# Performance work log

Hardware: AMD Instinct MI355X
Metric: run time of the kernel (lower is better)

Reference implementation:

```python
import math
import jax, jax.numpy as jnp
from jax import lax

D_MODEL = 1024
BATCH = 2
SEQ = 16384
DEPTH = 1
DEC_BATCH = 32
DEC_SEQ = 2048

ATT_HEADS = 8
ATT_HEAD_DIM = 64
ATT_WIDTH = ATT_HEADS * ATT_HEAD_DIM
DILATED_PATTERNS = ((128, 1), (512, 4), (2048, 16))
ATT_BLOCK = 64
NEG_INF = -1e30
DN_HEADS = 4
DN_HEAD_DIM = 128
DN_WIDTH = DN_HEADS * DN_HEAD_DIM
DN_CONV = 5
DN_CHUNK = 64
MIX_WIDTH = ATT_WIDTH + DN_WIDTH
IN_COLS = 3 * ATT_WIDTH + 4 * DN_WIDTH + 4 * DN_HEADS
FFN_DIM = 2816
FFN_CONV = 3
ROPE_THETA = 10000.0
NORM_EPS = 1e-6


def _rms_norm(x, gain):
    xf = x.astype(jnp.float32)
    y = xf * lax.rsqrt(jnp.mean(xf * xf, axis=-1, keepdims=True) + NORM_EPS)
    return (y * gain.astype(jnp.float32)).astype(x.dtype)


def _l2_norm(x):
    return x * lax.rsqrt(jnp.sum(x * x, axis=-1, keepdims=True) + NORM_EPS)


def _dwconv_centered(x, w):
    k_width = w.shape[0]
    pad = k_width // 2
    length = x.shape[1]
    xp = jnp.pad(x, ((0, 0), (pad, pad), (0, 0)))
    out = xp[:, 0:length] * w[0]
    for j in range(1, k_width):
        out = out + xp[:, j:j + length] * w[j]
    return out


def _rotary(x):
    length, dh = x.shape[1], x.shape[-1]
    half = dh // 2
    inv_freq = 1.0 / (ROPE_THETA ** (jnp.arange(half, dtype=jnp.float32) * 2.0 / dh))
    ang = jnp.arange(length, dtype=jnp.float32)[:, None] * inv_freq[None, :]
    cos = jnp.cos(ang)[None, :, None, :]
    sin = jnp.sin(ang)[None, :, None, :]
    x1, x2 = x[..., :half], x[..., half:]
    return jnp.concatenate([x1 * cos - x2 * sin, x2 * cos + x1 * sin], axis=-1)


def _band_attention(q, k, v, radius):
    n, length, h, dh = q.shape
    blk = ATT_BLOCK
    nn = -(-radius // blk)
    nb = -(-length // blk)
    lp = nb * blk
    qp = jnp.pad(q, ((0, 0), (0, lp - length), (0, 0), (0, 0))).reshape(n, nb, blk, h, dh)
    pad_kv = ((0, 0), (nn * blk, lp - length + nn * blk), (0, 0), (0, 0))
    kp = jnp.pad(k, pad_kv).reshape(n, nb + 2 * nn, blk, h, dh)
    vp = jnp.pad(v, pad_kv).reshape(n, nb + 2 * nn, blk, h, dh)
    kw = jnp.concatenate([kp[:, j:j + nb] for j in range(2 * nn + 1)], axis=2)
    vw = jnp.concatenate([vp[:, j:j + nb] for j in range(2 * nn + 1)], axis=2)
    qpos = jnp.arange(nb)[:, None] * blk + jnp.arange(blk)[None, :]
    kpos = jnp.arange(nb)[:, None] * blk - nn * blk + jnp.arange((2 * nn + 1) * blk)[None, :]
    valid = ((jnp.abs(qpos[:, :, None] - kpos[:, None, :]) <= radius)
             & (kpos[:, None, :] >= 0) & (kpos[:, None, :] < length))
    s = jnp.einsum('nbqhd,nbkhd->nbhqk', qp, kw) * (1.0 / math.sqrt(dh))
    s = jnp.where(valid[None, :, None, :, :], s, NEG_INF)
    m = jnp.max(s, axis=-1)
    p = jnp.exp(s - m[..., None])
    den = jnp.sum(p, axis=-1)
    num = jnp.einsum('nbhqk,nbkhd->nbqhd', p, vw).reshape(n, lp, h, dh)[:, :length]
    m = m.transpose(0, 1, 3, 2).reshape(n, lp, h)[:, :length]
    den = den.transpose(0, 1, 3, 2).reshape(n, lp, h)[:, :length]
    return num, m, den


def _dilated_window(q, k, v, window, dilation):
    b, length, h, dh = q.shape
    ld = length // dilation

    def to_sub(t):
        return t.reshape(b, ld, dilation, h, dh).transpose(0, 2, 1, 3, 4).reshape(b * dilation, ld, h, dh)

    num, m, den = _band_attention(to_sub(q), to_sub(k), to_sub(v), window // (2 * dilation))
    num = num.reshape(b, dilation, ld, h, dh).transpose(0, 2, 1, 3, 4).reshape(b, length, h, dh)
    m = m.reshape(b, dilation, ld, h).transpose(0, 2, 1, 3).reshape(b, length, h)
    den = den.reshape(b, dilation, ld, h).transpose(0, 2, 1, 3).reshape(b, length, h)
    return num, m, den


def _dilated_attention(q, k, v):
    parts = [_dilated_window(q, k, v, w, d) for (w, d) in DILATED_PATTERNS]
    m_all = parts[0][1]
    for part in parts[1:]:
        m_all = jnp.maximum(m_all, part[1])
    scale0 = jnp.exp(parts[0][1] - m_all)
    num = parts[0][0] * scale0[..., None]
    den = parts[0][2] * scale0
    for part in parts[1:]:
        sc = jnp.exp(part[1] - m_all)
        num = num + part[0] * sc[..., None]
        den = den + part[2] * sc
    return num / den[..., None]


def _gated_delta_rule(q, k, v, g, beta):
    b, length, h, dk = q.shape
    dv = v.shape[-1]
    c = DN_CHUNK
    nc = length // c

    def chunks(t):
        return t.reshape(b, nc, c, h, -1).transpose(0, 1, 3, 2, 4)

    q, k, v = chunks(q), chunks(k), chunks(v)
    g = g.reshape(b, nc, c, h).transpose(0, 1, 3, 2)
    beta = beta.reshape(b, nc, c, h).transpose(0, 1, 3, 2)
    gc = jnp.cumsum(g, axis=-1)
    tri = jnp.tril(jnp.ones((c, c), dtype=bool))
    strict = jnp.tril(jnp.ones((c, c), dtype=bool), -1)
    decay = jnp.exp(jnp.where(tri, gc[..., :, None] - gc[..., None, :], -jnp.inf))
    kb = k * beta[..., None]
    lmat = jnp.where(strict, jnp.einsum('bnhid,bnhjd->bnhij', kb, k) * decay, 0.0)
    amat = lmat + jnp.eye(c, dtype=lmat.dtype)
    rhs = jnp.concatenate([v * beta[..., None], kb * jnp.exp(gc)[..., None]], axis=-1)
    sol = lax.linalg.triangular_solve(amat, rhs, left_side=True, lower=True, unit_diagonal=True)
    u, w = sol[..., :dv], sol[..., dv:]
    qk = jnp.einsum('bnhid,bnhjd->bnhij', q, k) * decay
    q_dec = q * jnp.exp(gc)[..., None]
    g_last = gc[..., -1]
    k_dec = k * jnp.exp(g_last[..., None] - gc)[..., None]
    xs = tuple(t.swapaxes(0, 1) for t in (u, w, qk, q_dec, k_dec, g_last))

    def step(state, inp):
        u_c, w_c, qk_c, qd_c, kd_c, gl_c = inp
        v_new = u_c - jnp.einsum('bhcd,bhde->bhce', w_c, state)
        o_c = jnp.einsum('bhcd,bhde->bhce', qd_c, state) + jnp.einsum('bhij,bhje->bhie', qk_c, v_new)
        state = state * jnp.exp(gl_c)[..., None, None] + jnp.einsum('bhcd,bhce->bhde', kd_c, v_new)
        return state, o_c

    s0 = jnp.zeros((b, h, dk, dv), jnp.float32)
    _, o = lax.scan(step, s0, xs)
    return o.transpose(1, 0, 3, 2, 4).reshape(b, length, h, dv)


def _layer(x, norm1, w_in, att_q_norm, att_k_norm, dn_conv_w, dn_a_log, dn_dt_bias, dn_out_norm,
           w_out, norm2, w_up, ffn_conv_w, ffn_conv_b, w_down):
    b, length, _ = x.shape
    f32 = jnp.float32
    n = _rms_norm(x, norm1)
    proj = n @ w_in
    o1 = ATT_WIDTH
    o3 = 3 * ATT_WIDTH
    o4 = o3 + 3 * DN_WIDTH
    o5 = o4 + DN_WIDTH
    o6 = o5 + 2 * DN_HEADS
    att_q, att_k, att_v, dn_qkv, dn_g, dn_b, dn_a = jnp.split(proj, [o1, 2 * o1, o3, o4, o5, o6], axis=-1)

    hs = (b, length, ATT_HEADS, ATT_HEAD_DIM)
    aq = _rotary(_rms_norm(att_q.reshape(hs), att_q_norm).astype(f32))
    ak = _rotary(_rms_norm(att_k.reshape(hs), att_k_norm).astype(f32))
    av = att_v.reshape(hs).astype(f32)
    att_out = _dilated_attention(aq, ak, av).reshape(b, length, ATT_WIDTH).astype(x.dtype)

    qkv = jax.nn.silu(_dwconv_centered(dn_qkv, dn_conv_w).astype(f32))
    dq, dk, dv = jnp.split(qkv, [DN_WIDTH, 2 * DN_WIDTH], axis=-1)
    ds = (b, length, DN_HEADS, DN_HEAD_DIM)
    dq = _l2_norm(dq.reshape(ds)) * (DN_HEAD_DIM ** -0.5)
    dk = _l2_norm(dk.reshape(ds))
    dv = dv.reshape(ds)
    beta = jax.nn.sigmoid(dn_b.astype(f32)).reshape(b, length, 2, DN_HEADS)
    log_decay = -jnp.exp(dn_a_log.astype(f32)) * jax.nn.softplus(
        dn_a.astype(f32).reshape(b, length, 2, DN_HEADS) + dn_dt_bias.astype(f32))
    o_fwd = _gated_delta_rule(dq, dk, dv, log_decay[:, :, 0], beta[:, :, 0])
    flip = lambda t: jnp.flip(t, axis=1)
    o_bwd = flip(_gated_delta_rule(flip(dq), flip(dk), flip(dv), flip(log_decay[:, :, 1]), flip(beta[:, :, 1])))
    o_dn = _rms_norm(o_fwd + o_bwd, dn_out_norm) * jax.nn.silu(dn_g.astype(f32)).reshape(ds)
    dn_out = o_dn.reshape(b, length, DN_WIDTH).astype(x.dtype)

    h = x + jnp.concatenate([att_out, dn_out], axis=-1) @ w_out

    u = _dwconv_centered(_rms_norm(h, norm2) @ w_up, ffn_conv_w) + ffn_conv_b
    gate, up = jnp.split(u, 2, axis=-1)
    return h + (jax.nn.silu(gate) * up) @ w_down


def setup_inputs(seed: int = 0) -> dict:
    key = jax.random.key(seed)
    ks = jax.random.split(key, 20)
    f32 = jnp.float32

    def nrm(k, shape, scale):
        return jax.random.normal(k, shape, f32) * scale

    x_prompt = nrm(ks[0], (BATCH, SEQ, D_MODEL), 1.0)
    x_sample = nrm(ks[1], (DEC_BATCH, DEC_SEQ, D_MODEL), 1.0)
    norm1 = 1.0 + nrm(ks[2], (DEPTH, D_MODEL), 0.02)
    w_in = nrm(ks[3], (DEPTH, D_MODEL, IN_COLS), D_MODEL ** -0.5)
    att_q_norm = 1.0 + nrm(ks[4], (DEPTH, ATT_HEAD_DIM), 0.02)
    att_k_norm = 1.0 + nrm(ks[5], (DEPTH, ATT_HEAD_DIM), 0.02)
    dn_conv_w = nrm(ks[6], (DEPTH, DN_CONV, 3 * DN_WIDTH), DN_CONV ** -0.5)
    dn_a_log = jnp.log(jax.random.uniform(ks[7], (DEPTH, 2, DN_HEADS), f32, 1.0, 16.0))
    dt = jnp.exp(jax.random.uniform(ks[8], (DEPTH, 2, DN_HEADS), f32, math.log(1e-3), math.log(1e-1)))
    dn_dt_bias = dt + jnp.log(-jnp.expm1(-dt))
    dn_out_norm = 1.0 + nrm(ks[9], (DEPTH, DN_HEAD_DIM), 0.02)
    w_out = nrm(ks[10], (DEPTH, MIX_WIDTH, D_MODEL), MIX_WIDTH ** -0.5)
    norm2 = 1.0 + nrm(ks[11], (DEPTH, D_MODEL), 0.02)
    w_up = nrm(ks[12], (DEPTH, D_MODEL, 2 * FFN_DIM), D_MODEL ** -0.5)
    ffn_conv_w = nrm(ks[13], (DEPTH, FFN_CONV, 2 * FFN_DIM), FFN_CONV ** -0.5)
    ffn_conv_b = nrm(ks[14], (DEPTH, 2 * FFN_DIM), 0.02)
    w_down = nrm(ks[15], (DEPTH, FFN_DIM, D_MODEL), FFN_DIM ** -0.5)
    return {'x_prompt': x_prompt, 'x_sample': x_sample, 'norm1': norm1, 'w_in': w_in,
            'att_q_norm': att_q_norm, 'att_k_norm': att_k_norm, 'dn_conv_w': dn_conv_w,
            'dn_a_log': dn_a_log, 'dn_dt_bias': dn_dt_bias, 'dn_out_norm': dn_out_norm,
            'w_out': w_out, 'norm2': norm2, 'w_up': w_up, 'ffn_conv_w': ffn_conv_w,
            'ffn_conv_b': ffn_conv_b, 'w_down': w_down}


def reference(x_prompt, x_sample, norm1, w_in, att_q_norm, att_k_norm, dn_conv_w, dn_a_log,
              dn_dt_bias, dn_out_norm, w_out, norm2, w_up, ffn_conv_w, ffn_conv_b, w_down):
    def trunk(x):
        for l in range(DEPTH):
            x = _layer(x, norm1[l], w_in[l], att_q_norm[l], att_k_norm[l], dn_conv_w[l], dn_a_log[l],
                       dn_dt_bias[l], dn_out_norm[l], w_out[l], norm2[l], w_up[l], ffn_conv_w[l],
                       ffn_conv_b[l], w_down[l])
        return x

    y_prompt = trunk(x_prompt)
    y_sample = trunk(x_sample)
    return (y_prompt, y_sample)
```

## Files before the change

kernel.hip:

```cpp
#include <hip/hip_runtime.h>
#include <hip/hip_cooperative_groups.h>
#include <cstdio>
namespace cg = cooperative_groups;

typedef unsigned short u16;
typedef __attribute__((ext_vector_type(8))) short bf16x8;
typedef __attribute__((ext_vector_type(4))) float f32x4;
typedef __attribute__((ext_vector_type(4))) unsigned u32x4;
typedef __attribute__((ext_vector_type(2))) unsigned u32x2;
typedef __bf16 bf2_t __attribute__((ext_vector_type(2)));
typedef float f2_t __attribute__((ext_vector_type(2)));
#define DI __device__ __forceinline__

constexpr int TG = 32768;
constexpr int NPROJ = 3584;
constexpr size_t MiB = 1u << 20;
constexpr size_t WS_WIN = 0, WS_WOUT = 7 * MiB, WS_WUP = 9 * MiB, WS_WDOWN = 20 * MiB;
constexpr size_t WS_GATES = 27 * MiB, WS_LSE = 29 * MiB, WS_ROWSQ = 32 * MiB, WS_EGL = 34 * MiB;
constexpr size_t WS_NBUF = 35 * MiB;
constexpr size_t WS_PROJ = 99 * MiB;
constexpr size_t WS_HB = WS_PROJ, WS_ACT = WS_PROJ + 64 * MiB;
constexpr size_t WS_DNP = 339 * MiB, WS_ATTP = 435 * MiB, WS_DNOP = 531 * MiB, WS_OF = 819 * MiB;
constexpr int DNOP_BYTES = 73728;
constexpr int OP_WN = 0, OP_QD = 16384, OP_QK = 32768, OP_KDT = 40960, OP_UT = 57344;
constexpr int LDS_BYTES = 163840;
#ifndef PROBE_MASK
#define PROBE_MASK 0
#endif
#define REP(bit) for (int rep_ = 0; rep_ < (((PROBE_MASK) >> (bit)) & 1) + 1; ++rep_)

struct Params {
  const float *xp, *xs, *norm1, *w_in, *qn, *kn, *dn_conv_w, *a_log, *dt_bias, *out_norm, *w_out, *norm2, *w_up, *ffn_cw, *ffn_cb, *w_down;
  float* out; unsigned char* ws;
};

DI float bf2f(unsigned v) { return __uint_as_float(v << 16); }
DI float bflo(unsigned v) { return __uint_as_float(v << 16); }
DI float bfhi(unsigned v) { return __uint_as_float(v & 0xffff0000u); }
DI unsigned pk2(float lo, float hi) { f2_t v = {lo, hi}; bf2_t r = __builtin_convertvector(v, bf2_t); return __builtin_bit_cast(unsigned, r); }
DI u16 f2bf(float x) { return (u16)(pk2(x, 0.f) & 0xffffu); }
DI int opaque_tid() { int t = threadIdx.x; asm volatile("" : "+v"(t)); return t; }
DI float wave_sum(float v) {
#pragma unroll
  for (int o = 32; o > 0; o >>= 1) v += __shfl_xor(v, o);
  return v;
}
DI f32x4 mfma16(bf16x8 a, bf16x8 b, f32x4 c) { return __builtin_amdgcn_mfma_f32_16x16x32_bf16(a, b, c, 0, 0, 0); }
#define LAS __attribute__((address_space(3)))
DI void glds16(const void* g, unsigned ldsoff) {
  __builtin_amdgcn_global_load_lds((const __attribute__((address_space(1))) void*)g, (LAS void*)(unsigned long)ldsoff, 16, 0, 0);
}
DI int kperm(int k) { return (k & ~31) | (((k >> 2) & 3) << 3) | (((k >> 4) & 1) << 2) | (k & 3); }
DI float sigmoidf_(float x) { return 1.f / (1.f + __expf(-x)); }
DI float siluf_(float x) { return x / (1.f + __expf(-x)); }

DI void conv_weight(const float* __restrict__ W, int Nsrc, int K, int Nout, u16* __restrict__ WT, int mode, const float* __restrict__ scale,
                    long gtid, long nthr) {
  const int kgn = K >> 3;
  for (long idx = gtid; idx < (long)Nout * kgn; idx += nthr) {
    const int n = (int)(idx % Nout), kg = (int)(idx / Nout);
    int src = n;
    if (mode == 1) { const int pn = n >> 8, ct = n & 255; src = (ct < 128) ? (pn * 128 + ct) : (2816 + pn * 128 + ct - 128); }
    float v[8];
#pragma unroll
// ... 200 lines not shown
            const float mp = (pos != 0) ? 1.f : 0.f, mn = (pos != L - 1) ? 1.f : 0.f;
            const float G0 = cwg[0][0] * bflo(gp) * mp + cwg[1][0] * bflo(gc) + cwg[2][0] * bflo(gn) * mn + cbg[0];
            const float G1 = cwg[0][1] * bfhi(gp) * mp + cwg[1][1] * bfhi(gc) + cwg[2][1] * bfhi(gn) * mn + cbg[1];
            const float U0 = cwu[0][0] * bflo(up) * mp + cwu[1][0] * bflo(uc) + cwu[2][0] * bflo(un) * mn + cbu[0];
            const float U1 = cwu[0][1] * bfhi(up) * mp + cwu[1][1] * bfhi(uc) + cwu[2][1] * bfhi(un) * mn + cbu[1];
            *(unsigned*)(act + (long)lt * 2816 + hid) = pk2(siluf_(G0) * U0, siluf_(G1) * U1);
          }
          gp = gc; up = uc; gc = gn; uc = un;
        }
      }
    }
  }
}

DI void phase_prep(const Params& p, int grp, unsigned char* ws) {
  const int tidx = opaque_tid();
  const int L = (grp == 0) ? 16384 : 2048;
  const int lane = tidx & 63;
  const int gw = blockIdx.x * 8 + (tidx >> 6), NW = gridDim.x * 8;
  u16* proj = (u16*)(ws + WS_PROJ);
  {
    const int i = lane & 15;
    const float f0 = exp2f(-(float)(2 * i) * (13.287712379549449f / 32.f)), f1 = exp2f(-(float)(2 * i + 1) * (13.287712379549449f / 32.f));
    for (int base = gw * 4; base < TG * 16; base += NW * 4) {
      const int u = base + (lane >> 4), t = u >> 4, hs = u & 15;
      u16* ptr = proj + (long)t * NPROJ + hs * 64;
      const unsigned elo = *(const unsigned*)(ptr + 2 * i), ehi = *(const unsigned*)(ptr + 32 + 2 * i);
      float x1a = bflo(elo), x1b = bfhi(elo), x2a = bflo(ehi), x2b = bfhi(ehi);
      float ss = x1a * x1a + x1b * x1b + x2a * x2a + x2b * x2b;
      ss += __shfl_xor(ss, 1); ss += __shfl_xor(ss, 2); ss += __shfl_xor(ss, 4); ss += __shfl_xor(ss, 8);
      const float rs = rsqrtf(ss * (1.f / 64.f) + 1e-6f);
      const float* gn = (hs < 8) ? p.qn : p.kn;
      const float sc = (hs < 8) ? 0.125f : 1.f;
      x1a *= rs * gn[2 * i]; x1b *= rs * gn[2 * i + 1]; x2a *= rs * gn[32 + 2 * i]; x2b *= rs * gn[33 + 2 * i];
      const float pos = (float)(t & (L - 1));
      float s0, c0, s1, c1;
      sincosf(pos * f0, &s0, &c0); sincosf(pos * f1, &s1, &c1);
      const float o1a = (x1a * c0 - x2a * s0) * sc, o2a = (x2a * c0 + x1a * s0) * sc;
      const float o1b = (x1b * c1 - x2b * s1) * sc, o2b = (x2b * c1 + x1b * s1) * sc;
      *(unsigned*)(ptr + 2 * i) = pk2(o1a, o1b); *(unsigned*)(ptr + 32 + 2 * i) = pk2(o2a, o2b);
    }
  }
  {
    u16* dnp = (u16*)(ws + WS_DNP);
    for (int unit = gw; unit < 12 * (TG / 64); unit += NW) {
      const int s = unit % 12, r = unit / 12, t0 = r * 64;
      const int c = s * 128 + 2 * lane;
      float w0[5], w1[5];
#pragma unroll
      for (int j = 0; j < 5; ++j) { w0[j] = p.dn_conv_w[j * 1536 + c]; w1[j] = p.dn_conv_w[j * 1536 + c + 1]; }
      const u16* src = proj + 1536 + c;
      const int pos0 = t0 & (L - 1);
      unsigned win[5];
      win[0] = (pos0 >= 2) ? *(const unsigned*)(src + (long)(t0 - 2) * NPROJ) : 0u;
      win[1] = (pos0 >= 1) ? *(const unsigned*)(src + (long)(t0 - 1) * NPROJ) : 0u;
      win[2] = *(const unsigned*)(src + (long)t0 * NPROJ);
      win[3] = *(const unsigned*)(src + (long)(t0 + 1) * NPROJ);
      const float qs = (s < 4) ? 0.08838834764831845f : 1.f;
      for (int tb = 0; tb < 64; tb += 8) {
        unsigned nw[8];
#pragma unroll
        for (int u = 0; u < 8; ++u) nw[u] = (pos0 + tb + u + 2 < L) ? *(const unsigned*)(src + (long)(t0 + tb + u + 2) * NPROJ) : 0u;
#pragma unroll
// ... 68 lines not shown
      const int lt = base + r + kj * d;
      const int df = qi - kj;
      const bool valid = (df <= 64) && (df >= -64) && (lt >= s0) && (lt < s0 + L);
      const float s = valid ? sc[t][j] : -1e30f;
      sc[t][j] = s; mx = fmaxf(mx, s);
    }
  mx = fmaxf(mx, __shfl_xor(mx, 16)); mx = fmaxf(mx, __shfl_xor(mx, 32));
  float den = 0.f;
#pragma unroll
  for (int t = 0; t < 10; ++t)
#pragma unroll
    for (int j = 0; j < 4; ++j) { const float pe = (sc[t][j] > -1e29f) ? __expf(sc[t][j] - mx) : 0.f; sc[t][j] = pe; den += pe; }
  den += __shfl_xor(den, 16); den += __shfl_xor(den, 32);
  f32x4 oa[4];
#pragma unroll
  for (int n = 0; n < 4; ++n) oa[n] = (f32x4){0.f, 0.f, 0.f, 0.f};
#pragma unroll
  for (int tp = 0; tp < 5; ++tp) {
    u32x4 pu = {pk2(sc[2 * tp].x, sc[2 * tp].y), pk2(sc[2 * tp].z, sc[2 * tp].w), pk2(sc[2 * tp + 1].x, sc[2 * tp + 1].y), pk2(sc[2 * tp + 1].z, sc[2 * tp + 1].w)};
    const bf16x8 pa = __builtin_bit_cast(bf16x8, pu);
#pragma unroll
    for (int n = 0; n < 4; ++n) {
      const u16* vp = Vt + (n * 16 + c16) * 280 + ((tb >> 1) + tp) * 32 + g * 8;
      oa[n] = mfma16(pa, *(const bf16x8*)vp, oa[n]);
    }
  }
  u16* attp = (u16*)(ws + WS_ATTP); float* lse = (float*)(ws + WS_LSE);
#pragma unroll
  for (int j = 0; j < 4; ++j) {
    const int qs = g * 4 + j;
    const float dj = __shfl(den, qs);
    const float inv = 1.f / dj;
    const long lt = base + r + ((16 * w + qs) << dsh);
    u16* dst = attp + ((long)pat * TG + lt) * 512 + h * 64 + c16;
#pragma unroll
    for (int n = 0; n < 4; ++n) dst[n * 16] = f2bf(oa[n][j] * inv);
  }
  if (g == 0) { const long lt = base + r + ((long)qi << dsh); lse[((long)pat * TG + lt) * 8 + h] = mx + __logf(den); }
  __syncthreads();
}

DI void dnlocal_item(unsigned char* ws, unsigned char* smem, int item) {
  const int tidx = opaque_tid();
  const int ch = item >> 2, hd = item & 3;
  const int tid = tidx, lane = tid & 63, w = tid >> 6, c16 = lane & 15, g = lane >> 4;
  const int dir = tid >> 8, t8 = tid & 255;
  const u16* dnp = (const u16*)(ws + WS_DNP); const float* gates = (const float*)(ws + WS_GATES);
  unsigned char* Kl = smem; unsigned char* Ql = smem + 17408; unsigned char* Vl = smem + 34816;
  float* KK = (float*)(smem + 51200); float* QKm = (float*)(smem + 67584);
  float* Am = (float*)(smem + 83968);
  float* gcs = (float*)(smem + 116736);
  u16* Xs = (u16*)(smem + 51200);
  unsigned char* opnd = ws + WS_DNOP + (long)item * 2 * DNOP_BYTES;
  const long tok0 = (long)ch * 64;
  for (int e = tid; e < 3072; e += 512) {
    const int which = e >> 10, q = e & 1023, row = q >> 4, c8 = q & 15;
    const u32x4 v = *(const u32x4*)(dnp + (tok0 + row) * 1536 + which * 512 + hd * 128 + c8 * 8);
    unsigned char* dst = (which == 0) ? (Ql + row * 272) : (which == 1) ? (Kl + row * 272) : (Vl + row * 256);
    *(u32x4*)(dst + c8 * 16) = v;
// ... 91 lines not shown
      *(u32x4*)(opnd + dd * DNOP_BYTES + OP_QD + q * 16) = o;
    }
    {
      const int dk = t8 & 127, half = t8 >> 7;
      const float gl = gcs[dir * 64 + 63];
      u32x4* dst = (u32x4*)(opnd + dir * DNOP_BYTES + OP_KDT + dk * 128 + half * 64);
#pragma unroll
      for (int q = 0; q < 4; ++q) {
        float v[8];
#pragma unroll
        for (int jj = 0; jj < 8; ++jj) {
          const int i = half * 32 + (jj >> 2) * 16 + q * 4 + (jj & 3), ri = dir ? 63 - i : i;
          v[jj] = bf2f(*(const u16*)(Kl + ri * 272 + dk * 2)) * __expf(gl - gcs[dir * 64 + i]);
        }
        u32x4 o = {pk2(v[0], v[1]), pk2(v[2], v[3]), pk2(v[4], v[5]), pk2(v[6], v[7])};
        dst[q] = o;
      }
      if (t8 == 0) ((float*)(ws + WS_EGL))[item * 2 + dir] = __expf(gl);
    }
  }
  __syncthreads();
}

DI int scan_ldsoff(int q) {
  int lo;
  if (q < 2048) { const int a = q >> 10, qq = q & 1023; lo = a * 17408 + (qq >> 4) * 272 + (qq & 15) * 16; }
  else if (q < 2560) { const int qq = q - 2048; lo = 34816 + (qq >> 3) * 144 + (qq & 7) * 16; }
  else if (q < 3584) { const int qq = q - 2560; lo = 44032 + (qq >> 3) * 144 + (qq & 7) * 16; }
  else { const int qq = q - 3584; lo = 62464 + (qq >> 3) * 144 + (qq & 7) * 16; }
  return lo;
}
DI void scan_step(int m, int nc, int dir, int hd, int chunk0, unsigned char* ws, unsigned char* smem, const float* egl, u16* obuf,
                  f32x4 (&S)[8], u32x4 (&pw)[9], u32x4 (&pl)[9], float& egw, float& egl_next, int tid, int w, int c16, int g) {
  {
    const int chk = chunk0 + (dir ? nc - 1 - m : m);
    const float eg = egw;
    int tz = tid; asm volatile("" : "+v"(tz));
    if (m + 2 < nc) {
      const int chn = chunk0 + (dir ? nc - 3 - m : m + 2);
      const unsigned char* src = ws + WS_DNOP + ((long)(chn * 4 + hd) * 2 + dir) * DNOP_BYTES + tz * 16;
#pragma unroll
      for (int i = 0; i < 9; ++i) pl[i] = *(const u32x4*)(src + i * 8192);
      int z0 = 0; asm volatile("" : "+v"(z0));
      egw = egl[(chn * 4 + hd) * 2 + dir + z0];
    }
    const unsigned char* B = smem + (m & 1) * 80896;
    bf16x8 sb[4];
#pragma unroll
    for (int kb = 0; kb < 4; ++kb) {
      u32x4 u = {pk2(S[2 * kb].x, S[2 * kb].y), pk2(S[2 * kb].z, S[2 * kb].w), pk2(S[2 * kb + 1].x, S[2 * kb + 1].y), pk2(S[2 * kb + 1].z, S[2 * kb + 1].w)};
      sb[kb] = __builtin_bit_cast(bf16x8, u);
    }
    f32x4 va[4], oa[4];
#pragma unroll
    for (int mt = 0; mt < 4; ++mt) {
      const u32x2 uu = *(const u32x2*)(B + 62464 + (16 * w + c16) * 144 + (mt * 16 + g * 4) * 2);
      va[mt] = (f32x4){bflo(uu.x), bfhi(uu.x), bflo(uu.y), bfhi(uu.y)};
      oa[mt] = (f32x4){0.f, 0.f, 0.f, 0.f};
    }
#pragma unroll
    for (int mt = 0; mt < 4; ++mt)
#pragma unroll
      for (int kb = 0; kb < 4; ++kb) {
        const unsigned char* ap = B + (mt * 16 + c16) * 272 + (kb * 32 + g * 8) * 2;
        va[mt] = mfma16(*(const bf16x8*)ap, sb[kb], va[mt]);
        oa[mt] = mfma16(*(const bf16x8*)(ap + 17408), sb[kb], oa[mt]);
      }
    bf16x8 vb[2];
#pragma unroll
    for (int cb = 0; cb < 2; ++cb) {
      u32x4 u = {pk2(va[2 * cb].x, va[2 * cb].y), pk2(va[2 * cb].z, va[2 * cb].w), pk2(va[2 * cb + 1].x, va[2 * cb + 1].y), pk2(va[2 * cb + 1].z, va[2 * cb + 1].w)};
      vb[cb] = __builtin_bit_cast(bf16x8, u);
    }
#pragma unroll
    for (int mt = 0; mt < 4; ++mt)
#pragma unroll
      for (int cb = 0; cb < 2; ++cb) {
        const unsigned char* ap = B + 34816 + (mt * 16 + c16) * 144 + (cb * 32 + g * 8) * 2;
        oa[mt] = mfma16(*(const bf16x8*)ap, vb[cb], oa[mt]);
      }
#pragma unroll
    for (int t = 0; t < 8; ++t) {
      f32x4 s = {S[t].x * eg, S[t].y * eg, S[t].z * eg, S[t].w * eg};
#pragma unroll
      for (int cb = 0; cb < 2; ++cb) {
        const unsigned char* ap = B + 44032 + (t * 16 + c16) * 144 + (cb * 32 + g * 8) * 2;
        s = mfma16(*(const bf16x8*)ap, vb[cb], s);
      }
      S[t] = s;
    }
#pragma unroll
    for (int mt = 0; mt < 4; ++mt)
#pragma unroll
      for (int j = 0; j < 4; ++j) {
        const int i = mt * 16 + g * 4 + j;
        const long tok = (long)chk * 64 + (dir ? 63 - i : i);
        obuf[tok * 512 + hd * 128 + 16 * w + c16] = f2bf(oa[mt][j]);
      }
    if (m + 1 < nc) {
      unsigned char* nb = smem + ((m + 1) & 1) * 80896;
#pragma unroll
      for (int i = 0; i < 9; ++i) *(u32x4*)(nb + scan_ldsoff(tz + 512 * i)) = pw[i];
    }
    __syncthreads();
  }
}

DI void scan_chain(int grp, unsigned char* ws, unsigned char* smem, int chain) {
  const int tidx = opaque_tid();
  const int L = (grp == 0) ? 16384 : 2048, nc = L >> 6;
  const int dir = chain & 1, hd = (chain >> 1) & 3, sq = chain >> 3;
  const int tid = tidx, lane = tid & 63, w = tid >> 6, c16 = lane & 15, g = lane >> 4;
  const int chunk0 = sq * nc;
  const float* egl = (const float*)(ws + WS_EGL);
  u16* obuf = (u16*)(ws + WS_OF) + (long)dir * TG * 512;
  f32x4 S[8];
#pragma unroll
  for (int t = 0; t < 8; ++t) S[t] = (f32x4){0.f, 0.f, 0.f, 0.f};
  u32x4 preA[9], preB[9];
  float egA, egB;
  {
    const int chk = chunk0 + (dir ? nc - 1 : 0);
    const unsigned char* src = ws + WS_DNOP + ((long)(chk * 4 + hd) * 2 + dir) * DNOP_BYTES + tid * 16;
#pragma unroll
    for (int i = 0; i < 9; ++i) preA[i] = *(const u32x4*)(src + i * 8192);
    egA = egl[(chk * 4 + hd) * 2 + dir];
  }
  __syncthreads();
#pragma unroll
  for (int i = 0; i < 9; ++i) *(u32x4*)(smem + scan_ldsoff(tid + 512 * i)) = preA[i];
  {
    const int chk = chunk0 + (dir ? nc - 2 : 1);
    const unsigned char* src = ws + WS_DNOP + ((long)(chk * 4 + hd) * 2 + dir) * DNOP_BYTES + tid * 16;
#pragma unroll
    for (int i = 0; i < 9; ++i) preA[i] = *(const u32x4*)(src + i * 8192);
    egB = egl[(chk * 4 + hd) * 2 + dir];
  }
  __syncthreads();
  for (int m = 0; m < nc; m += 2) {
    scan_step(m, nc, dir, hd, chunk0, ws, smem, egl, obuf, S, preA, preB, egA, egA, tid, w, c16, g);
    scan_step(m + 1, nc, dir, hd, chunk0, ws, smem, egl, obuf, S, preB, preA, egB, egB, tid, w, c16, g);
  }
}

DI void phase_merge(const Params& p, unsigned char* ws) {
  const int tidx = opaque_tid();
  const int lane = tidx & 63;
  const int gw = blockIdx.x * 8 + (tidx >> 6), NW = gridDim.x * 8;
  const u16* attp = (const u16*)(ws + WS_ATTP); const float* lse = (const float*)(ws + WS_LSE);
  const u16* of = (const u16*)(ws + WS_OF); const u16* proj = (const u16*)(ws + WS_PROJ);
  u16* mix = (u16*)(ws + WS_NBUF);
  f32x4 gn0 = *(const f32x4*)(p.out_norm + (lane & 15) * 8), gn1 = *(const f32x4*)(p.out_norm + (lane & 15) * 8 + 4);
  for (int t = gw; t < TG; t += NW) {
    {
      const int h = lane >> 3;
      const float l0 = lse[((long)0 * TG + t) * 8 + h], l1 = lse[((long)1 * TG + t) * 8 + h], l2 = lse[((long)2 * TG + t) * 8 + h];
      const float mx = fmaxf(l0, fmaxf(l1, l2));
      float w0 = __expf(l0 - mx), w1 = __expf(l1 - mx), w2 = __expf(l2 - mx);
      const float inv = 1.f / (w0 + w1 + w2); w0 *= inv; w1 *= inv; w2 *= inv;
      const u32x4 a = *(const u32x4*)(attp + ((long)0 * TG + t) * 512 + lane * 8);
      const u32x4 b = *(const u32x4*)(attp + ((long)1 * TG + t) * 512 + lane * 8);
      const u32x4 c = *(const u32x4*)(attp + ((long)2 * TG + t) * 512 + lane * 8);
      u32x4 o;
      o.x = pk2(w0 * bflo(a.x) + w1 * bflo(b.x) + w2 * bflo(c.x), w0 * bfhi(a.x) + w1 * bfhi(b.x) + w2 * bfhi(c.x));
// ... 4 lines not shown
    }
    {
      const u32x4 a = *(const u32x4*)(of + (long)t * 512 + lane * 8);
      const u32x4 b = *(const u32x4*)(of + ((long)TG + t) * 512 + lane * 8);
      const u32x4 gg = *(const u32x4*)(proj + (long)t * NPROJ + 3072 + lane * 8);
      float o[8] = {bflo(a.x) + bflo(b.x), bfhi(a.x) + bfhi(b.x), bflo(a.y) + bflo(b.y), bfhi(a.y) + bfhi(b.y),
                    bflo(a.z) + bflo(b.z), bfhi(a.z) + bfhi(b.z), bflo(a.w) + bflo(b.w), bfhi(a.w) + bfhi(b.w)};
      float ss = 0.f;
#pragma unroll
      for (int i = 0; i < 8; ++i) ss += o[i] * o[i];
      ss += __shfl_xor(ss, 1); ss += __shfl_xor(ss, 2); ss += __shfl_xor(ss, 4); ss += __shfl_xor(ss, 8);
      const float rs = rsqrtf(ss * (1.f / 128.f) + 1e-6f);
      const float gv[8] = {bflo(gg.x), bfhi(gg.x), bflo(gg.y), bfhi(gg.y), bflo(gg.z), bfhi(gg.z), bflo(gg.w), bfhi(gg.w)};
      const float gn[8] = {gn0.x, gn0.y, gn0.z, gn0.w, gn1.x, gn1.y, gn1.z, gn1.w};
      float y[8];
#pragma unroll
      for (int i = 0; i < 8; ++i) y[i] = o[i] * rs * gn[i] * siluf_(gv[i]);
      u32x4 ov = {pk2(y[0], y[1]), pk2(y[2], y[3]), pk2(y[4], y[5]), pk2(y[6], y[7])};
      *(u32x4*)(mix + (long)t * 1024 + 512 + lane * 8) = ov;
    }
  }
}

extern __shared__ __attribute__((aligned(16))) unsigned char smem[];

__global__ void __launch_bounds__(512) mk_fwd(Params p) {
  cg::grid_group grid = cg::this_grid();
  unsigned char* ws = p.ws;
  {
    const long gtid = (long)blockIdx.x * 512 + opaque_tid(), nthr = (long)gridDim.x * 512;
    conv_weight(p.w_in, 3600, 1024, NPROJ, (u16*)(ws + WS_WIN), 0, nullptr, gtid, nthr);
    conv_weight(p.w_out, 1024, 1024, 1024, (u16*)(ws + WS_WOUT), 0, nullptr, gtid, nthr);
    conv_weight(p.w_up, 5632, 1024, 5632, (u16*)(ws + WS_WUP), 1, p.norm2, gtid, nthr);
    conv_weight(p.w_down, 1024, 2816, 1024, (u16*)(ws + WS_WDOWN), 0, nullptr, gtid, nthr);
  }
#pragma unroll 1
  for (int grp = 0; grp < 3; ++grp) {
    const float* xg = (grp == 0) ? p.xp : (p.xs + (long)(grp - 1) * TG * 1024);
    float* outg = p.out + (long)grp * TG * 1024;
    REP(0) { phase_norm(p, xg, ws, smem); __syncthreads(); }
    grid.sync();
    REP(1) gemm_phase<1>(p, grp, ws, smem, xg, outg);
    grid.sync();
    phase_prep(p, grp, ws);
    grid.sync();
    {
      REP(2) for (int it = blockIdx.x; it < 6144; it += gridDim.x) attn_item(grp, ws, smem, it);
      REP(4) for (int it = blockIdx.x; it < 2048; it += gridDim.x) dnlocal_item(ws, smem, it);
    }
    grid.sync();
    {
      const int nchains = (grp == 0) ? 16 : 128;
      REP(3) for (int c = blockIdx.x; c < nchains; c += gridDim.x) scan_chain(grp, ws, smem, c);
    }
    grid.sync();
    REP(0) phase_merge(p, ws);
    grid.sync();
    REP(1) gemm_phase<2>(p, grp, ws, smem, xg, outg);
    grid.sync();
    REP(1) gemm_phase<3>(p, grp, ws, smem, xg, outg);
    grid.sync();
    gemm_phase<4>(p, grp, ws, smem, xg, outg);
    if (grp < 2) grid.sync();
  }
}

extern "C" void kernel_launch(void* const* d_in, const int* in_sizes, int n_in, void* d_out, int out_size,
                              void* d_ws, size_t ws_size, hipStream_t stream) {
  static int grid_blocks = 0;
  if (!grid_blocks) {
    int dev = 0, cus = 0, per_cu = 0;
    (void)hipGetDevice(&dev);
    (void)hipDeviceGetAttribute(&cus, hipDeviceAttributeMultiprocessorCount, dev);
    (void)hipFuncSetAttribute((const void*)mk_fwd, hipFuncAttributeMaxDynamicSharedMemorySize, LDS_BYTES);
    (void)hipOccupancyMaxActiveBlocksPerMultiprocessor(&per_cu, (const void*)mk_fwd, 512, LDS_BYTES);
    if (per_cu < 1) per_cu = 1;
    grid_blocks = cus * per_cu;
    if (ws_size < 883 * MiB) fprintf(stderr, "workspace too small: %zu\n", ws_size);
  }
  Params p{};
  p.xp = (const float*)d_in[0]; p.xs = (const float*)d_in[1]; p.norm1 = (const float*)d_in[2]; p.w_in = (const float*)d_in[3];
  p.qn = (const float*)d_in[4]; p.kn = (const float*)d_in[5]; p.dn_conv_w = (const float*)d_in[6]; p.a_log = (const float*)d_in[7];
  p.dt_bias = (const float*)d_in[8]; p.out_norm = (const float*)d_in[9]; p.w_out = (const float*)d_in[10]; p.norm2 = (const float*)d_in[11];
  p.w_up = (const float*)d_in[12]; p.ffn_cw = (const float*)d_in[13]; p.ffn_cb = (const float*)d_in[14]; p.w_down = (const float*)d_in[15];
  p.out = (float*)d_out; p.ws = (unsigned char*)d_ws;
  void* args[] = {&p};
  hipError_t e = hipLaunchCooperativeKernel((void*)mk_fwd, dim3(grid_blocks), dim3(512), args, LDS_BYTES, stream);
  if (e != hipSuccess) fprintf(stderr, "cooperative launch failed: %s (grid %d)\n", hipGetErrorString(e), grid_blocks);
}
```

Before: 7.516 ms.

## Add hierarchical XCD grid barrier, async LDS-prefetched scan, vectorized attention stores

Most cooperative grid.sync calls become a custom two-level barrier that counts arrivals per XCD before a top-level rendezvous. This is meant to cut cross-die atomic traffic per phase boundary, at the risk of deadlock-prone spin logic with a timeout escape. The DeltaNet scan now streams its chunk operands straight into swizzled LDS with global_load_lds double buffering and explicitly scheduled MFMA/load interleaving, replacing register staging. Attention output MFMAs are transposed so each lane writes packed 8-byte stores, the rotary prep batches four loads per lane and shares one sincos per token, and opaque_tid is rebuilt from readfirstlane and mbcnt.

```diff
diff --git a/kernel.hip b/kernel.hip
--- a/kernel.hip
+++ b/kernel.hip
@@ -17,6 +17,7 @@
 constexpr size_t MiB = 1u << 20;
 constexpr size_t WS_WIN = 0, WS_WOUT = 7 * MiB, WS_WUP = 9 * MiB, WS_WDOWN = 20 * MiB;
 constexpr size_t WS_GATES = 27 * MiB, WS_LSE = 29 * MiB, WS_ROWSQ = 32 * MiB, WS_EGL = 34 * MiB;
+constexpr size_t WS_BAR = 34 * MiB + 512 * 1024;
 constexpr size_t WS_NBUF = 35 * MiB;
 constexpr size_t WS_PROJ = 99 * MiB;
 constexpr size_t WS_HB = WS_PROJ, WS_ACT = WS_PROJ + 64 * MiB;
@@ -27,6 +28,7 @@
 #ifndef PROBE_MASK
 #define PROBE_MASK 0
 #endif
+#define GSYNC() do { xcd_barrier(xb); if ((PROBE_MASK >> 7) & 1) xcd_barrier(xb); } while (0)
 #define REP(bit) for (int rep_ = 0; rep_ < (((PROBE_MASK) >> (bit)) & 1) + 1; ++rep_)
 
 struct Params {
@@ -39,7 +41,11 @@
 DI float bfhi(unsigned v) { return __uint_as_float(v & 0xffff0000u); }
 DI unsigned pk2(float lo, float hi) { f2_t v = {lo, hi}; bf2_t r = __builtin_convertvector(v, bf2_t); return __builtin_bit_cast(unsigned, r); }
 DI u16 f2bf(float x) { return (u16)(pk2(x, 0.f) & 0xffffu); }
-DI int opaque_tid() { int t = threadIdx.x; asm volatile("" : "+v"(t)); return t; }
+DI int opaque_tid() {
+  const int wv = __builtin_amdgcn_readfirstlane((int)threadIdx.x >> 6);
+  int ln;
+  asm volatile("v_mbcnt_lo_u32_b32 %0, -1, 0\n\tv_mbcnt_hi_u32_b32 %0, -1, %0" : "=v"(ln));
+  return (wv << 6) | ln; }
 DI float wave_sum(float v) {
 #pragma unroll
   for (int o = 32; o > 0; o >>= 1) v += __shfl_xor(v, o);
@@ -286,23 +292,34 @@
   {
     const int i = lane & 15;
     const float f0 = exp2f(-(float)(2 * i) * (13.287712379549449f / 32.f)), f1 = exp2f(-(float)(2 * i + 1) * (13.287712379549449f / 32.f));
-    for (int base = gw * 4; base < TG * 16; base += NW * 4) {
-      const int u = base + (lane >> 4), t = u >> 4, hs = u & 15;
-      u16* ptr = proj + (long)t * NPROJ + hs * 64;
-      const unsigned elo = *(const unsigned*)(ptr + 2 * i), ehi = *(const unsigned*)(ptr + 32 + 2 * i);
-      float x1a = bflo(elo), x1b = bfhi(elo), x2a = bflo(ehi), x2b = bfhi(ehi);
-      float ss = x1a * x1a + x1b * x1b + x2a * x2a + x2b * x2b;
-      ss += __shfl_xor(ss, 1); ss += __shfl_xor(ss, 2); ss += __shfl_xor(ss, 4); ss += __shfl_xor(ss, 8);
-      const float rs = rsqrtf(ss * (1.f / 64.f) + 1e-6f);
-      const float* gn = (hs < 8) ? p.qn : p.kn;
-      const float sc = (hs < 8) ? 0.125f : 1.f;
-      x1a *= rs * gn[2 * i]; x1b *= rs * gn[2 * i + 1]; x2a *= rs * gn[32 + 2 * i]; x2b *= rs * gn[33 + 2 * i];
-      const float pos = (float)(t & (L - 1));
+    for (int base = gw * 16; base < TG * 16; base += NW * 16) {
+      unsigned elo[4], ehi[4];
+#pragma unroll
+      for (int k = 0; k < 4; ++k) {
+        const int u = base + (lane >> 4) + 4 * k, t = u >> 4, hs = u & 15;
+        const u16* ptr = proj + (long)t * NPROJ + hs * 64;
+        elo[k] = *(const unsigned*)(ptr + 2 * i); ehi[k] = *(const unsigned*)(ptr + 32 + 2 * i);
+      }
       float s0, c0, s1, c1;
-      sincosf(pos * f0, &s0, &c0); sincosf(pos * f1, &s1, &c1);
-      const float o1a = (x1a * c0 - x2a * s0) * sc, o2a = (x2a * c0 + x1a * s0) * sc;
-      const float o1b = (x1b * c1 - x2b * s1) * sc, o2b = (x2b * c1 + x1b * s1) * sc;
-      *(unsigned*)(ptr + 2 * i) = pk2(o1a, o1b); *(unsigned*)(ptr + 32 + 2 * i) = pk2(o2a, o2b);
+      {
+        const float pos = (float)((base >> 4) & (L - 1));
+        sincosf(pos * f0, &s0, &c0); sincosf(pos * f1, &s1, &c1);
+      }
+#pragma unroll
+      for (int k = 0; k < 4; ++k) {
+        const int u = base + (lane >> 4) + 4 * k, t = u >> 4, hs = u & 15;
+        u16* ptr = proj + (long)t * NPROJ + hs * 64;
+        float x1a = bflo(elo[k]), x1b = bfhi(elo[k]), x2a = bflo(ehi[k]), x2b = bfhi(ehi[k]);
+        float ss = x1a * x1a + x1b * x1b + x2a * x2a + x2b * x2b;
+        ss += __shfl_xor(ss, 1); ss += __shfl_xor(ss, 2); ss += __shfl_xor(ss, 4); ss += __shfl_xor(ss, 8);
+        const float rs = rsqrtf(ss * (1.f / 64.f) + 1e-6f);
+        const float* gn = (hs < 8) ? p.qn : p.kn;
+        const float sc = (hs < 8) ? 0.125f : 1.f;
+        x1a *= rs * gn[2 * i]; x1b *= rs * gn[2 * i + 1]; x2a *= rs * gn[32 + 2 * i]; x2b *= rs * gn[33 + 2 * i];
+        const float o1a = (x1a * c0 - x2a * s0) * sc, o2a = (x2a * c0 + x1a * s0) * sc;
+        const float o1b = (x1b * c1 - x2b * s1) * sc, o2b = (x2b * c1 + x1b * s1) * sc;
+        *(unsigned*)(ptr + 2 * i) = pk2(o1a, o1b); *(unsigned*)(ptr + 32 + 2 * i) = pk2(o2a, o2b);
+      }
     }
   }
   {
@@ -417,19 +434,19 @@
 #pragma unroll
     for (int n = 0; n < 4; ++n) {
       const u16* vp = Vt + (n * 16 + c16) * 280 + ((tb >> 1) + tp) * 32 + g * 8;
-      oa[n] = mfma16(pa, *(const bf16x8*)vp, oa[n]);
+      oa[n] = mfma16(*(const bf16x8*)vp, pa, oa[n]);
     }
   }
   u16* attp = (u16*)(ws + WS_ATTP); float* lse = (float*)(ws + WS_LSE);
-#pragma unroll
-  for (int j = 0; j < 4; ++j) {
-    const int qs = g * 4 + j;
-    const float dj = __shfl(den, qs);
-    const float inv = 1.f / dj;
-    const long lt = base + r + ((16 * w + qs) << dsh);
-    u16* dst = attp + ((long)pat * TG + lt) * 512 + h * 64 + c16;
-#pragma unroll
-    for (int n = 0; n < 4; ++n) dst[n * 16] = f2bf(oa[n][j] * inv);
+  {
+    const float inv = 1.f / den;
+    const long lt = base + r + ((long)qi << dsh);
+    u16* dst = attp + ((long)pat * TG + lt) * 512 + h * 64 + g * 4;
+#pragma unroll
+    for (int n = 0; n < 4; ++n) {
+      u32x2 ov = {pk2(oa[n].x * inv, oa[n].y * inv), pk2(oa[n].z * inv, oa[n].w * inv)};
+      *(u32x2*)(dst + n * 16) = ov;
+    }
   }
   if (g == 0) { const long lt = base + r + ((long)qi << dsh); lse[((long)pat * TG + lt) * 8 + h] = mx + __logf(den); }
   __syncthreads();
@@ -567,89 +584,99 @@
   __syncthreads();
 }
 
-DI int scan_ldsoff(int q) {
-  int lo;
-  if (q < 2048) { const int a = q >> 10, qq = q & 1023; lo = a * 17408 + (qq >> 4) * 272 + (qq & 15) * 16; }
-  else if (q < 2560) { const int qq = q - 2048; lo = 34816 + (qq >> 3) * 144 + (qq & 7) * 16; }
-  else if (q < 3584) { const int qq = q - 2560; lo = 44032 + (qq >> 3) * 144 + (qq & 7) * 16; }
-  else { const int qq = q - 3584; lo = 62464 + (qq >> 3) * 144 + (qq & 7) * 16; }
-  return lo;
-}
-DI void scan_step(int m, int nc, int dir, int hd, int chunk0, unsigned char* ws, unsigned char* smem, const float* egl, u16* obuf,
-                  f32x4 (&S)[8], u32x4 (&pw)[9], u32x4 (&pl)[9], float& egw, float& egl_next, int tid, int w, int c16, int g) {
-  {
-    const int chk = chunk0 + (dir ? nc - 1 - m : m);
-    const float eg = egw;
-    int tz = tid; asm volatile("" : "+v"(tz));
-    if (m + 2 < nc) {
-      const int chn = chunk0 + (dir ? nc - 3 - m : m + 2);
-      const unsigned char* src = ws + WS_DNOP + ((long)(chn * 4 + hd) * 2 + dir) * DNOP_BYTES + tz * 16;
-#pragma unroll
-      for (int i = 0; i < 9; ++i) pl[i] = *(const u32x4*)(src + i * 8192);
-      int z0 = 0; asm volatile("" : "+v"(z0));
-      egw = egl[(chn * 4 + hd) * 2 + dir + z0];
-    }
-    const unsigned char* B = smem + (m & 1) * 80896;
-    bf16x8 sb[4];
-#pragma unroll
-    for (int kb = 0; kb < 4; ++kb) {
-      u32x4 u = {pk2(S[2 * kb].x, S[2 * kb].y), pk2(S[2 * kb].z, S[2 * kb].w), pk2(S[2 * kb + 1].x, S[2 * kb + 1].y), pk2(S[2 * kb + 1].z, S[2 * kb + 1].w)};
-      sb[kb] = __builtin_bit_cast(bf16x8, u);
-    }
-    f32x4 va[4], oa[4];
-#pragma unroll
-    for (int mt = 0; mt < 4; ++mt) {
-      const u32x2 uu = *(const u32x2*)(B + 62464 + (16 * w + c16) * 144 + (mt * 16 + g * 4) * 2);
-      va[mt] = (f32x4){bflo(uu.x), bfhi(uu.x), bflo(uu.y), bfhi(uu.y)};
-      oa[mt] = (f32x4){0.f, 0.f, 0.f, 0.f};
-    }
+constexpr int SCAN_BUF = 73728 + 256;
+DI void glds4(const void* g, unsigned ldsoff) {
+  __builtin_amdgcn_global_load_lds((const __attribute__((address_space(1))) void*)g, (LAS void*)(unsigned long)ldsoff, 4, 0, 0);
+}
+DI void scan_issue(const unsigned char* src, const float* egp, unsigned ldsbase, int tid) {
+#pragma unroll
+  for (int i = 0; i < 9; ++i) {
+    const int q = tid + 512 * i;
+    int sq;
+    if (i < 4) sq = (q & ~15) | ((q & 15) ^ ((q >> 4) & 15));
+    else sq = (q & ~7) | ((q & 7) ^ ((q >> 4) & 7));
+    glds16(src + sq * 16, ldsbase + q * 16);
+  }
+  if (tid < 64) glds4(egp, ldsbase + 73728 + tid * 4);
+}
+#define SB_ __builtin_amdgcn_sched_barrier(0)
+DI void scan_compute(const unsigned char* B, int chk, int dir, int hd, u16* obuf, f32x4 (&S)[8], int w, int c16, int g) {
+  const float eg = *(const float*)(B + 73728);
+  const int x15 = c16, x7 = (c16 >> 1) & 7;
+  bf16x8 sb[4];
+#pragma unroll
+  for (int kb = 0; kb < 4; ++kb) {
+    u32x4 u = {pk2(S[2 * kb].x, S[2 * kb].y), pk2(S[2 * kb].z, S[2 * kb].w), pk2(S[2 * kb + 1].x, S[2 * kb + 1].y), pk2(S[2 * kb + 1].z, S[2 * kb + 1].w)};
+    sb[kb] = __builtin_bit_cast(bf16x8, u);
+  }
+  f32x4 va[4], oa[4];
+#pragma unroll
+  for (int mt = 0; mt < 4; ++mt) {
+    const u32x2 uu = *(const u32x2*)(B + 57344 + (16 * w + c16) * 128 + (((mt * 2 + (g >> 1)) ^ x7) << 4) + (g & 1) * 8);
+    va[mt] = (f32x4){bflo(uu.x), bfhi(uu.x), bflo(uu.y), bfhi(uu.y)};
+    oa[mt] = (f32x4){0.f, 0.f, 0.f, 0.f};
+  }
+  const unsigned char* wrow = B + c16 * 256;
+  bf16x8 f0[8], f1[8];
+#define LDWQ_(dst, kb) _Pragma("unroll") for (int mt = 0; mt < 4; ++mt) { const unsigned char* ap = wrow + mt * 4096 + ((((kb) * 4 + g) ^ x15) << 4); dst[mt] = *(const bf16x8*)ap; dst[4 + mt] = *(const bf16x8*)(ap + 16384); }
+#define MMWQ_(src, kb) _Pragma("unroll") for (int mt = 0; mt < 4; ++mt) { va[mt] = mfma16(src[mt], sb[kb], va[mt]); oa[mt] = mfma16(sb[kb], src[4 + mt], oa[mt]); }
+  LDWQ_(f0, 0); LDWQ_(f1, 1); SB_;
+  MMWQ_(f0, 0); SB_;
+  LDWQ_(f0, 2); SB_;
+  MMWQ_(f1, 1); SB_;
+  LDWQ_(f1, 3); SB_;
+  MMWQ_(f0, 2); SB_;
+  {
+    const unsigned char* qrow = B + 32768 + c16 * 128;
 #pragma unroll
     for (int mt = 0; mt < 4; ++mt)
 #pragma unroll
-      for (int kb = 0; kb < 4; ++kb) {
-        const unsigned char* ap = B + (mt * 16 + c16) * 272 + (kb * 32 + g * 8) * 2;
-        va[mt] = mfma16(*(const bf16x8*)ap, sb[kb], va[mt]);
-        oa[mt] = mfma16(*(const bf16x8*)(ap + 17408), sb[kb], oa[mt]);
-      }
-    bf16x8 vb[2];
-#pragma unroll
-    for (int cb = 0; cb < 2; ++cb) {
-      u32x4 u = {pk2(va[2 * cb].x, va[2 * cb].y), pk2(va[2 * cb].z, va[2 * cb].w), pk2(va[2 * cb + 1].x, va[2 * cb + 1].y), pk2(va[2 * cb + 1].z, va[2 * cb + 1].w)};
-      vb[cb] = __builtin_bit_cast(bf16x8, u);
-    }
-#pragma unroll
-    for (int mt = 0; mt < 4; ++mt)
-#pragma unroll
-      for (int cb = 0; cb < 2; ++cb) {
-        const unsigned char* ap = B + 34816 + (mt * 16 + c16) * 144 + (cb * 32 + g * 8) * 2;
-        oa[mt] = mfma16(*(const bf16x8*)ap, vb[cb], oa[mt]);
-      }
-#pragma unroll
-    for (int t = 0; t < 8; ++t) {
-      f32x4 s = {S[t].x * eg, S[t].y * eg, S[t].z * eg, S[t].w * eg};
-#pragma unroll
-      for (int cb = 0; cb < 2; ++cb) {
-        const unsigned char* ap = B + 44032 + (t * 16 + c16) * 144 + (cb * 32 + g * 8) * 2;
-        s = mfma16(*(const bf16x8*)ap, vb[cb], s);
-      }
-      S[t] = s;
-    }
-#pragma unroll
-    for (int mt = 0; mt < 4; ++mt)
-#pragma unroll
-      for (int j = 0; j < 4; ++j) {
-        const int i = mt * 16 + g * 4 + j;
-        const long tok = (long)chk * 64 + (dir ? 63 - i : i);
-        obuf[tok * 512 + hd * 128 + 16 * w + c16] = f2bf(oa[mt][j]);
-      }
-    if (m + 1 < nc) {
-      unsigned char* nb = smem + ((m + 1) & 1) * 80896;
-#pragma unroll
-      for (int i = 0; i < 9; ++i) *(u32x4*)(nb + scan_ldsoff(tz + 512 * i)) = pw[i];
-    }
-    __syncthreads();
-  }
-}
+      for (int cb = 0; cb < 2; ++cb) f0[mt * 2 + cb] = *(const bf16x8*)(qrow + mt * 2048 + (((cb * 4 + g) ^ x7) << 4));
+  }
+  SB_;
+  MMWQ_(f1, 3); SB_;
+#undef LDWQ_
+#undef MMWQ_
+  bf16x8 vb[2];
+#pragma unroll
+  for (int cb = 0; cb < 2; ++cb) {
+    u32x4 u = {pk2(va[2 * cb].x, va[2 * cb].y), pk2(va[2 * cb].z, va[2 * cb].w), pk2(va[2 * cb + 1].x, va[2 * cb + 1].y), pk2(va[2 * cb + 1].z, va[2 * cb + 1].w)};
+    vb[cb] = __builtin_bit_cast(bf16x8, u);
+  }
+  const unsigned char* krow = B + 40960 + c16 * 128;
+#define LDKD_(dst, t0) _Pragma("unroll") for (int t = 0; t < 4; ++t) _Pragma("unroll") for (int cb = 0; cb < 2; ++cb) dst[t * 2 + cb] = *(const bf16x8*)(krow + ((t0) + t) * 2048 + (((cb * 4 + g) ^ x7) << 4));
+  LDKD_(f1, 0); SB_;
+#pragma unroll
+  for (int mt = 0; mt < 4; ++mt)
+#pragma unroll
+    for (int cb = 0; cb < 2; ++cb) oa[mt] = mfma16(vb[cb], f0[mt * 2 + cb], oa[mt]);
+  SB_;
+  LDKD_(f0, 4); SB_;
+#pragma unroll
+  for (int t = 0; t < 4; ++t) {
+    f32x4 s = {S[t].x * eg, S[t].y * eg, S[t].z * eg, S[t].w * eg};
+#pragma unroll
+    for (int cb = 0; cb < 2; ++cb) s = mfma16(f1[t * 2 + cb], vb[cb], s);
+    S[t] = s;
+  }
+  SB_;
+#pragma unroll
+  for (int t = 0; t < 4; ++t) {
+    f32x4 s = {S[4 + t].x * eg, S[4 + t].y * eg, S[4 + t].z * eg, S[4 + t].w * eg};
+#pragma unroll
+    for (int cb = 0; cb < 2; ++cb) s = mfma16(f0[t * 2 + cb], vb[cb], s);
+    S[4 + t] = s;
+  }
+#undef LDKD_
+#pragma unroll
+  for (int mt = 0; mt < 4; ++mt) {
+    const int i = mt * 16 + c16;
+    const long tok = (long)chk * 64 + (dir ? 63 - i : i);
+    u32x2 ov = {pk2(oa[mt].x, oa[mt].y), pk2(oa[mt].z, oa[mt].w)};
+    *(u32x2*)(obuf + tok * 512 + hd * 128 + 16 * w + g * 4) = ov;
+  }
+}
+#undef SB_
 
 DI void scan_chain(int grp, unsigned char* ws, unsigned char* smem, int chain) {
   const int tidx = opaque_tid();
@@ -662,29 +689,22 @@
   f32x4 S[8];
 #pragma unroll
   for (int t = 0; t < 8; ++t) S[t] = (f32x4){0.f, 0.f, 0.f, 0.f};
-  u32x4 preA[9], preB[9];
-  float egA, egB;
+  __syncthreads();
   {
     const int chk = chunk0 + (dir ? nc - 1 : 0);
-    const unsigned char* src = ws + WS_DNOP + ((long)(chk * 4 + hd) * 2 + dir) * DNOP_BYTES + tid * 16;
-#pragma unroll
-    for (int i = 0; i < 9; ++i) preA[i] = *(const u32x4*)(src + i * 8192);
-    egA = egl[(chk * 4 + hd) * 2 + dir];
-  }
-  __syncthreads();
-#pragma unroll
-  for (int i = 0; i < 9; ++i) *(u32x4*)(smem + scan_ldsoff(tid + 512 * i)) = preA[i];
-  {
-    const int chk = chunk0 + (dir ? nc - 2 : 1);
-    const unsigned char* src = ws + WS_DNOP + ((long)(chk * 4 + hd) * 2 + dir) * DNOP_BYTES + tid * 16;
-#pragma unroll
-    for (int i = 0; i < 9; ++i) preA[i] = *(const u32x4*)(src + i * 8192);
-    egB = egl[(chk * 4 + hd) * 2 + dir];
-  }
-  __syncthreads();
-  for (int m = 0; m < nc; m += 2) {
-    scan_step(m, nc, dir, hd, chunk0, ws, smem, egl, obuf, S, preA, preB, egA, egA, tid, w, c16, g);
-    scan_step(m + 1, nc, dir, hd, chunk0, ws, smem, egl, obuf, S, preB, preA, egB, egB, tid, w, c16, g);
+    const long it = (long)(chk * 4 + hd) * 2 + dir;
+    scan_issue(ws + WS_DNOP + it * DNOP_BYTES, egl + it, 0u, tid);
+  }
+  __syncthreads();
+  for (int m = 0; m < nc; ++m) {
+    const int chk = chunk0 + (dir ? nc - 1 - m : m);
+    if (m + 1 < nc) {
+      const int chn = chunk0 + (dir ? nc - 2 - m : m + 1);
+      const long it = (long)(chn * 4 + hd) * 2 + dir;
+      scan_issue(ws + WS_DNOP + it * DNOP_BYTES, egl + it, (unsigned)(((m + 1) & 1) * SCAN_BUF), tid);
+    }
+    scan_compute(smem + (m & 1) * SCAN_BUF, chk, dir, hd, obuf, S, w, c16, g);
+    __syncthreads();
   }
 }
 
@@ -735,11 +755,77 @@
   }
 }
 
+
+#define XB_TMO      128
+#define XB_XCNT(j)  (256  + 64 * (j))
+#define XB_XSUB(j)  (1280 + 64 * (j))
+#define XB_XGEN(j)  (2304 + 64 * (j))
+#define XB_TOP      3328
+#define XB_TOPGEN   3392
+#define XCD_BAR_WORDS 3456
+#define XB_SPIN_CAP (1u << 18)
+DI unsigned xb_ld(unsigned* p)              { return __hip_atomic_load(p, __ATOMIC_RELAXED, __HIP_MEMORY_SCOPE_AGENT); }
+DI unsigned xb_add(unsigned* p, unsigned v) { return __hip_atomic_fetch_add(p, v, __ATOMIC_RELAXED, __HIP_MEMORY_SCOPE_AGENT); }
+DI unsigned xb_xcc_id() { return (unsigned)__builtin_amdgcn_s_getreg((3 << 11) | 20) & 0xFu; }
+#define XB_SPIN(cond, bar) do { unsigned _sp = 0; while (cond) { __builtin_amdgcn_s_sleep(1); \
+    if ((++_sp & 255u) == 0u) { if (xb_ld(&(bar)[XB_TMO])) break; if (_sp > XB_SPIN_CAP) { atomicAdd(&(bar)[XB_TMO], 1u); break; } } } } while (0)
+struct XcdBarrier { unsigned* bar; unsigned x; volatile LAS unsigned* st; };
+DI XcdBarrier xcd_barrier_post(unsigned* bar, volatile LAS unsigned* st) {
+  XcdBarrier b; b.bar = bar; b.x = xb_xcc_id(); b.st = st;
+  if (opaque_tid() == 0) (void)xb_add(&bar[XB_XCNT(b.x)], 1u);
+  return b;
+}
+DI void xcd_barrier_complete(unsigned* bar, unsigned x, unsigned& nloc, unsigned& nx) {
+  const unsigned G = gridDim.x * gridDim.y * gridDim.z;
+  unsigned sum, cnt, mine, sp = 0u;
+  for (;;) {
+    sum = 0u; cnt = 0u; mine = 0u;
+#pragma unroll
+    for (unsigned j = 0; j < 16; ++j) { const unsigned c = xb_ld(&bar[XB_XCNT(j)]); sum += c; cnt += (c > 0u) ? 1u : 0u; mine = (j == x) ? c : mine; }
+    if (sum == G) break;
+    __builtin_amdgcn_s_sleep(1);
+    if ((++sp & 255u) == 0u) { if (xb_ld(&bar[XB_TMO])) break; if (sp > XB_SPIN_CAP) { atomicAdd(&bar[XB_TMO], 1u); break; } }
+  }
+  nloc = mine > 0u ? mine : 1u; nx = cnt > 0u ? cnt : 1u;
+}
+DI void xcd_barrier(const XcdBarrier& b) {
+  asm volatile("s_waitcnt vmcnt(0)" ::: "memory");
+  __syncthreads();
+  if (opaque_tid() == 0) {
+    unsigned* bar = b.bar;
+    __builtin_amdgcn_s_waitcnt(0);
+    unsigned nloc = b.st[0], nx = b.st[1];
+    if (nloc == 0u) { xcd_barrier_complete(bar, b.x, nloc, nx); b.st[0] = nloc; b.st[1] = nx; }
+    const unsigned old = xb_add(&bar[XB_XSUB(b.x)], 1u);
+    const unsigned gen = old / nloc;
+    if (old + 1u == (gen + 1u) * nloc) {
+      __builtin_amdgcn_fence(__ATOMIC_RELEASE, "agent");
+      asm volatile("s_waitcnt vmcnt(0)" ::: "memory");
+      const unsigned og = xb_add(&bar[XB_TOP], 1u);
+      const unsigned tg = og / nx;
+      if (og + 1u == (tg + 1u) * nx) xb_add(&bar[XB_TOPGEN], 1u);
+      else XB_SPIN(xb_ld(&bar[XB_TOPGEN]) == tg, bar);
+      __builtin_amdgcn_fence(__ATOMIC_ACQUIRE, "agent");
+      xb_add(&bar[XB_XGEN(b.x)], 1u);
+      asm volatile("s_waitcnt vmcnt(0)" ::: "memory");
+    } else {
+      XB_SPIN(xb_ld(&bar[XB_XGEN(b.x)]) == gen, bar);
+      __builtin_amdgcn_fence(__ATOMIC_ACQUIRE, "agent");
+      asm volatile("s_waitcnt vmcnt(0)" ::: "memory");
+    }
+  }
+  __syncthreads();
+}
+
 extern __shared__ __attribute__((aligned(16))) unsigned char smem[];
 
 __global__ void __launch_bounds__(512) mk_fwd(Params p) {
   cg::grid_group grid = cg::this_grid();
   unsigned char* ws = p.ws;
+  volatile LAS unsigned* xst = (volatile LAS unsigned*)(unsigned long)(LDS_BYTES - 16);
+  if (opaque_tid() == 0) { xst[0] = 0u; xst[1] = 0u; }
+  __syncthreads();
+  const XcdBarrier xb = xcd_barrier_post((unsigned*)(ws + WS_BAR), xst);
   {
     const long gtid = (long)blockIdx.x * 512 + opaque_tid(), nthr = (long)gridDim.x * 512;
     conv_weight(p.w_in, 3600, 1024, NPROJ, (u16*)(ws + WS_WIN), 0, nullptr, gtid, nthr);
@@ -752,29 +838,29 @@
     const float* xg = (grp == 0) ? p.xp : (p.xs + (long)(grp - 1) * TG * 1024);
     float* outg = p.out + (long)grp * TG * 1024;
     REP(0) { phase_norm(p, xg, ws, smem); __syncthreads(); }
-    grid.sync();
+    if (grp == 0) grid.sync(); else GSYNC();
     REP(1) gemm_phase<1>(p, grp, ws, smem, xg, outg);
-    grid.sync();
+    GSYNC();
     phase_prep(p, grp, ws);
-    grid.sync();
+    GSYNC();
     {
       REP(2) for (int it = blockIdx.x; it < 6144; it += gridDim.x) attn_item(grp, ws, smem, it);
       REP(4) for (int it = blockIdx.x; it < 2048; it += gridDim.x) dnlocal_item(ws, smem, it);
     }
-    grid.sync();
+    GSYNC();
     {
       const int nchains = (grp == 0) ? 16 : 128;
       REP(3) for (int c = blockIdx.x; c < nchains; c += gridDim.x) scan_chain(grp, ws, smem, c);
     }
-    grid.sync();
-    REP(0) phase_merge(p, ws);
-    grid.sync();
+    GSYNC();
+    REP(5) phase_merge(p, ws);
+    GSYNC();
     REP(1) gemm_phase<2>(p, grp, ws, smem, xg, outg);
-    grid.sync();
+    GSYNC();
     REP(1) gemm_phase<3>(p, grp, ws, smem, xg, outg);
-    grid.sync();
+    GSYNC();
     gemm_phase<4>(p, grp, ws, smem, xg, outg);
-    if (grp < 2) grid.sync();
+    if (grp < 2) GSYNC();
   }
 }
 
@@ -797,6 +883,7 @@
   p.dt_bias = (const float*)d_in[8]; p.out_norm = (const float*)d_in[9]; p.w_out = (const float*)d_in[10]; p.norm2 = (const float*)d_in[11];
   p.w_up = (const float*)d_in[12]; p.ffn_cw = (const float*)d_in[13]; p.ffn_cb = (const float*)d_in[14]; p.w_down = (const float*)d_in[15];
   p.out = (float*)d_out; p.ws = (unsigned char*)d_ws;
+  (void)hipMemsetAsync((unsigned char*)d_ws + WS_BAR, 0, 16384, stream);
   void* args[] = {&p};
   hipError_t e = hipLaunchCooperativeKernel((void*)mk_fwd, dim3(grid_blocks), dim3(512), args, LDS_BYTES, stream);
   if (e != hipSuccess) fprintf(stderr, "cooperative launch failed: %s (grid %d)\n", hipGetErrorString(e), grid_blocks);
```

Measured after the change: 6.575 ms. 1.14x faster.
